# Kernel tuning notes

Measured on AMD Instinct MI355X. Metric: run time of the kernel, lower is better.

Reference implementation:

```python
import jax, jax.numpy as jnp
from jax import lax
import numpy as np

D_MODEL = 1024
BATCH = 32
SEQ = 2048
DEPTH = 2

GRID_W = 64
CTX_LEN = 256
HEAD_DIM = 64
N_HEADS_TOTAL = D_MODEL // HEAD_DIM
A_GROUPS = N_HEADS_TOTAL // 4
NA_HEADS = N_HEADS_TOTAL // 4
SW_Q_HEADS = N_HEADS_TOTAL - A_GROUPS - NA_HEADS
SW_KV_HEADS = max(1, SW_Q_HEADS // 4)
SW_GROUP = SW_Q_HEADS // SW_KV_HEADS
A_WIDTH = A_GROUPS * HEAD_DIM
NA_WIDTH = NA_HEADS * HEAD_DIM
SW_Q_WIDTH = SW_Q_HEADS * HEAD_DIM
SW_KV_WIDTH = SW_KV_HEADS * HEAD_DIM
MIX_WIDTH = A_WIDTH + NA_WIDTH + SW_Q_WIDTH
PROJ_WIDTHS = (A_WIDTH, A_WIDTH, NA_WIDTH, NA_WIDTH, NA_WIDTH, SW_Q_WIDTH, SW_KV_WIDTH, SW_KV_WIDTH)
IN_WIDTH = sum(PROJ_WIDTHS)
CHUNK = 128
NA_ROWS = 8
NA_COLS = 16
SW_WINDOW = 128
SW_BLOCK = 128
ROPE_BASE = 10000.0
ROPE_HALF = HEAD_DIM // 2
ROPE_FREQS = ROPE_HALF // 2
D_FF = 4 * D_MODEL
DEEPNORM_ALPHA = (2 * DEPTH) ** 0.25
DEEPNORM_BETA = (8 * DEPTH) ** -0.25
LN_EPS = 1e-5
NEG_INF = -1e30


def layer_norm(x, g, b):
    xf = x.astype(jnp.float32)
    mu = jnp.mean(xf, axis=-1, keepdims=True)
    var = jnp.mean(jnp.square(xf - mu), axis=-1, keepdims=True)
    return ((xf - mu) * lax.rsqrt(var + LN_EPS)).astype(x.dtype) * g + b


def modulate(x, shift, scale):
    return x * (1.0 + scale) + shift


def post_norm_residual(x, y, g, b):
    return layer_norm(DEEPNORM_ALPHA * x + y, g, b)


def split_projection(p):
    idx = [int(i) for i in np.cumsum(PROJ_WIDTHS)[:-1]]
    return jnp.split(p, idx, axis=-1)


def to_heads(t, n):
    b, l, _ = t.shape
    return t.reshape(b, l, n, HEAD_DIM).transpose(0, 2, 1, 3)


def to_gqa_q(t):
    b, l, _ = t.shape
    return t.reshape(b, l, SW_KV_HEADS, SW_GROUP, HEAD_DIM).transpose(0, 2, 3, 1, 4)


def merge_heads(t):
    b, h, l, d = t.shape
    return t.transpose(0, 2, 1, 3).reshape(b, l, h * d)


def merge_gqa(t):
    b, kv, g, l, d = t.shape
    return t.transpose(0, 3, 1, 2, 4).reshape(b, l, kv * g * d)


def _rotate(t, ang):
    t1, t2 = jnp.split(t, 2, axis=-1)
    cos, sin = jnp.cos(ang), jnp.sin(ang)
    return jnp.concatenate([t1 * cos - t2 * sin, t1 * sin + t2 * cos], axis=-1)


def axial_rope(t, row_pos, col_pos):
    inv_freq = ROPE_BASE ** (-jnp.arange(ROPE_FREQS, dtype=jnp.float32) / ROPE_FREQS)
    ang_r = row_pos.astype(jnp.float32)[:, None] * inv_freq
    ang_c = col_pos.astype(jnp.float32)[:, None] * inv_freq
    tf = t.astype(jnp.float32)
    out = jnp.concatenate([_rotate(tf[..., :ROPE_HALF], ang_r), _rotate(tf[..., ROPE_HALF:], ang_c)], axis=-1)
    return out.astype(t.dtype)


def attn_probs(scores, sink=None):
    parts = [s.astype(jnp.float32) for s in scores]
    if sink is not None:
        parts.append(jnp.broadcast_to(sink.astype(jnp.float32), parts[0].shape[:-1] + (1,)))
    p = jax.nn.softmax(jnp.concatenate(parts, axis=-1), axis=-1)
    sizes = [s.shape[-1] for s in scores]
    idx = [int(i) for i in np.cumsum(sizes)[:-1]]
    return jnp.split(p[..., :sum(sizes)], idx, axis=-1)


def gmlp_chunk_mix(u, v, ln_g, ln_b, w_s, b_s):
    b, l, _ = v.shape
    v = layer_norm(v, ln_g, ln_b).reshape(b, l // CHUNK, CHUNK, A_GROUPS, HEAD_DIM)
    mixed = jnp.einsum('gij,bnjgc->bnigc', w_s, v) + b_s.T[None, None, :, :, None]
    return u * mixed.reshape(b, l, A_WIDTH)


def ctx_self_attention(q, k, v, sink):
    s = jnp.einsum('bkgqd,bkcd->bkgqc', q, k) * (HEAD_DIM ** -0.5)
    (p,) = attn_probs([s], sink)
    return jnp.einsum('bkgqc,bkcd->bkgqd', p.astype(v.dtype), v)


def neighbourhood_attention(q, k, v, kc, vc, rpb):
    b, h, s, d = q.shape
    rows = s // GRID_W
    win_r = min(NA_ROWS, rows)
    qg = q.reshape(b, h, rows, GRID_W, d)
    kg = k.reshape(b, h, rows, GRID_W, d)
    vg = v.reshape(b, h, rows, GRID_W, d)
    cq = jnp.arange(GRID_W)
    cs = jnp.clip(cq - NA_COLS // 2, 0, GRID_W - NA_COLS)
    col_ok = (cq[None, :] >= cs[:, None]) & (cq[None, :] < cs[:, None] + NA_COLS)
    dc = jnp.clip(cq[None, :] - cq[:, None], -(NA_COLS - 1), NA_COLS - 1) + NA_COLS - 1
    rpb_col = rpb[:, :, dc]
    mask = jnp.tile(col_ok, (1, win_r))
    scale = HEAD_DIM ** -0.5

    def one_row(args):
        q_r, r = args
        rs = jnp.clip(r - win_r // 2, 0, rows - win_r)
        k_r = lax.dynamic_slice_in_dim(kg, rs, win_r, axis=2).reshape(b, h, win_r * GRID_W, d)
        v_r = lax.dynamic_slice_in_dim(vg, rs, win_r, axis=2).reshape(b, h, win_r * GRID_W, d)
        dr = rs + jnp.arange(win_r) - r + NA_ROWS - 1
        bias = jnp.take(rpb_col, dr, axis=1).transpose(0, 2, 1, 3).reshape(h, GRID_W, win_r * GRID_W)
        s_loc = jnp.einsum('bhqd,bhkd->bhqk', q_r, k_r).astype(jnp.float32) * scale + bias.astype(jnp.float32)
        s_loc = jnp.where(mask, s_loc, NEG_INF)
        s_ctx = jnp.einsum('bhqd,bhcd->bhqc', q_r, kc) * scale
        p_loc, p_ctx = attn_probs([s_loc, s_ctx])
        return (jnp.einsum('bhqk,bhkd->bhqd', p_loc.astype(v.dtype), v_r)
                + jnp.einsum('bhqc,bhcd->bhqd', p_ctx.astype(v.dtype), vc))

    out = lax.map(one_row, (jnp.moveaxis(qg, 2, 0), jnp.arange(rows)))
    return jnp.moveaxis(out, 0, 2).reshape(b, h, s, d)


def sliding_window_attention(q, k, v, kc, vc, sink):
    b, kv, g, s, d = q.shape
    nb = s // SW_BLOCK
    pad = ((0, 0), (0, 0), (SW_BLOCK, SW_BLOCK), (0, 0))
    kp = jnp.pad(k, pad).reshape(b, kv, nb + 2, SW_BLOCK, d)
    vp = jnp.pad(v, pad).reshape(b, kv, nb + 2, SW_BLOCK, d)
    band = lambda t: jnp.concatenate([t[:, :, :-2], t[:, :, 1:-1], t[:, :, 2:]], axis=3)
    kb, vb = band(kp), band(vp)
    qb = q.reshape(b, kv, g, nb, SW_BLOCK, d)
    k_rel = jnp.arange(3 * SW_BLOCK) - SW_BLOCK
    band_ok = jnp.abs(k_rel[None, :] - jnp.arange(SW_BLOCK)[:, None]) <= SW_WINDOW
    scale = HEAD_DIM ** -0.5

    def one_block(args):
        q_i, k_i, v_i, i = args
        k_abs = i * SW_BLOCK + k_rel
        ok = band_ok & ((k_abs >= 0) & (k_abs < s))[None, :]
        s_loc = jnp.einsum('bkgqd,bknd->bkgqn', q_i, k_i).astype(jnp.float32) * scale
        s_loc = jnp.where(ok, s_loc, NEG_INF)
        s_ctx = jnp.einsum('bkgqd,bkcd->bkgqc', q_i, kc) * scale
        p_loc, p_ctx = attn_probs([s_loc, s_ctx], sink)
        return (jnp.einsum('bkgqn,bknd->bkgqd', p_loc.astype(v.dtype), v_i)
                + jnp.einsum('bkgqc,bkcd->bkgqd', p_ctx.astype(v.dtype), vc))

    out = lax.map(one_block, (jnp.moveaxis(qb, 3, 0), jnp.moveaxis(kb, 2, 0), jnp.moveaxis(vb, 2, 0), jnp.arange(nb)))
    return jnp.moveaxis(out, 0, 3).reshape(b, kv, g, s, d)


def squared_relu_mlp(h, w1, w2):
    return jnp.square(jax.nn.relu(h @ w1)) @ w2


def trunk_layer(x, xc, c, c_ctx, w_mod, b_mod, w_in, a_ln_g, a_ln_b, a_ws, a_bs, na_rpb, sw_sink,
                w_out, ln1_g, ln1_b, w1, w2, ln2_g, ln2_b, update_ctx):
    s = x.shape[1]
    pos = jnp.arange(s)
    row_pos, col_pos = pos // GRID_W, pos % GRID_W
    mod = jax.nn.silu(c) @ w_mod + b_mod
    mod_c = jax.nn.silu(c_ctx)[None] @ w_mod + b_mod
    sh1, sc1, g1, sh2, sc2, g2 = [m[:, None, :] for m in jnp.split(mod, 6, axis=-1)]
    sh1c, sc1c, g1c, sh2c, sc2c, g2c = [m[:, None, :] for m in jnp.split(mod_c, 6, axis=-1)]

    a_u, a_v, na_q, na_k, na_v, sw_q, sw_k, sw_v = split_projection(modulate(x, sh1, sc1) @ w_in)
    ca_u, ca_v, cna_q, cna_k, cna_v, csw_q, csw_k, csw_v = split_projection(modulate(xc, sh1c, sc1c) @ w_in)
    sink = sw_sink.reshape(SW_KV_HEADS, SW_GROUP)[None, :, :, None, None]

    kc_na, vc_na = to_heads(cna_k, NA_HEADS), to_heads(cna_v, NA_HEADS)
    kc_sw, vc_sw = to_heads(csw_k, SW_KV_HEADS), to_heads(csw_v, SW_KV_HEADS)

    y_a = gmlp_chunk_mix(jax.nn.gelu(a_u), jax.nn.gelu(a_v), a_ln_g, a_ln_b, a_ws, a_bs)
    y_na = neighbourhood_attention(to_heads(na_q, NA_HEADS), to_heads(na_k, NA_HEADS), to_heads(na_v, NA_HEADS),
                                   kc_na, vc_na, na_rpb)
    q_sw = axial_rope(to_gqa_q(sw_q), row_pos, col_pos)
    k_sw = axial_rope(to_heads(sw_k, SW_KV_HEADS), row_pos, col_pos)
    y_sw = sliding_window_attention(q_sw, k_sw, to_heads(sw_v, SW_KV_HEADS), kc_sw, vc_sw, sink)
    y = jnp.concatenate([y_a, merge_heads(y_na), merge_gqa(y_sw)], axis=-1) @ w_out
    x_new = post_norm_residual(x, g1 * y, ln1_g, ln1_b)
    x_new = post_norm_residual(x_new, g2 * squared_relu_mlp(modulate(x_new, sh2, sc2), w1, w2), ln2_g, ln2_b)

    if update_ctx:
        yc_a = gmlp_chunk_mix(jax.nn.gelu(ca_u), jax.nn.gelu(ca_v), a_ln_g, a_ln_b, a_ws, a_bs)
        yc_na = ctx_self_attention(to_heads(cna_q, NA_HEADS)[:, :, None], kc_na, vc_na, None)[:, :, 0]
        yc_sw = ctx_self_attention(to_gqa_q(csw_q), kc_sw, vc_sw, sink)
        yc = jnp.concatenate([yc_a, merge_heads(yc_na), merge_gqa(yc_sw)], axis=-1) @ w_out
        xc = post_norm_residual(xc, g1c * yc, ln1_g, ln1_b)
        xc = post_norm_residual(xc, g2c * squared_relu_mlp(modulate(xc, sh2c, sc2c), w1, w2), ln2_g, ln2_b)
    return x_new, xc


def setup_inputs(seed: int = 0) -> dict:
    key = jax.random.key(seed)
    ks = jax.random.split(key, 20)
    n = lambda k, shape: jax.random.normal(k, shape, jnp.float32)
    return {
        'x': n(ks[0], (BATCH, SEQ, D_MODEL)),
        'c': n(ks[1], (BATCH, D_MODEL)),
        'ctx': n(ks[2], (BATCH, CTX_LEN, D_MODEL)),
        'c_ctx': n(ks[3], (D_MODEL,)),
        'w_mod': n(ks[4], (DEPTH, D_MODEL, 6 * D_MODEL)) * D_MODEL ** -0.5,
        'b_mod': n(ks[5], (DEPTH, 6 * D_MODEL)) * 0.02,
        'w_in': n(ks[6], (DEPTH, D_MODEL, IN_WIDTH)) * D_MODEL ** -0.5,
        'a_ln_g': 1.0 + 0.02 * n(ks[7], (DEPTH, A_WIDTH)),
        'a_ln_b': 0.02 * n(ks[8], (DEPTH, A_WIDTH)),
        'a_ws': n(ks[9], (DEPTH, A_GROUPS, CHUNK, CHUNK)) * CHUNK ** -0.5,
        'a_bs': 1.0 + 0.02 * n(ks[10], (DEPTH, A_GROUPS, CHUNK)),
        'na_rpb': 0.1 * n(ks[11], (DEPTH, NA_HEADS, 2 * NA_ROWS - 1, 2 * NA_COLS - 1)),
        'sw_sink': n(ks[12], (DEPTH, SW_Q_HEADS)),
        'w_out': n(ks[13], (DEPTH, MIX_WIDTH, D_MODEL)) * (MIX_WIDTH ** -0.5 * DEEPNORM_BETA),
        'ln1_g': 1.0 + 0.02 * n(ks[14], (DEPTH, D_MODEL)),
        'ln1_b': 0.02 * n(ks[15], (DEPTH, D_MODEL)),
        'w1': n(ks[16], (DEPTH, D_MODEL, D_FF)) * D_MODEL ** -0.5,
# ... rest of the reference not shown
```

## Files before the change

kernel.hip:

```cpp
#include <hip/hip_runtime.h>
#include <hip/hip_cooperative_groups.h>
#include <cstdio>
#include <cstdint>
namespace cg = cooperative_groups;

typedef unsigned short bf16_t;
typedef short bf16x8 __attribute__((ext_vector_type(8)));
typedef short bf16x4 __attribute__((ext_vector_type(4)));
typedef float f32x4 __attribute__((ext_vector_type(4)));
typedef unsigned u32x2 __attribute__((ext_vector_type(2)));
typedef unsigned u32x4 __attribute__((ext_vector_type(4)));
#define LAS __attribute__((address_space(3)))

constexpr int DM = 1024, NB = 32, SEQ = 2048, CTXL = 256, TL = NB * SEQ, TC = NB * CTXL, TT = TL + TC, DFF = 4096, INW = 2048;
constexpr int NTHREADS = 512, NWAVES = 8;
constexpr int LDS_BYTES = 136 * 1024;
constexpr float ALPHA = 1.41421356237f;
constexpr float LOG2E = 1.4426950408889634f;

constexpr size_t OFF_WIN = 0;
constexpr size_t OFF_WOUT = OFF_WIN + 2ull * 2048 * 1024 * 2;
constexpr size_t OFF_W1 = OFF_WOUT + 2ull * 1024 * 1024 * 2;
constexpr size_t OFF_W2 = OFF_W1 + 2ull * 4096 * 1024 * 2;
constexpr size_t OFF_AWS = OFF_W2 + 2ull * 4096 * 1024 * 2;
constexpr size_t OFF_MOD = OFF_AWS + 2ull * 4 * 128 * 128 * 2;
constexpr size_t OFF_ROPE = OFF_MOD + 2ull * 33 * 6144 * 4;
constexpr size_t OFF_BAR = OFF_ROPE + 8192;
constexpr size_t OFF_XZ = OFF_BAR + 256;
constexpr size_t OFF_U = OFF_XZ + (size_t)TT * 1024 * 4;
constexpr size_t WS_END = OFF_U + (size_t)TT * 4096 * 2;
constexpr size_t OFF_P = OFF_U;
constexpr size_t OFF_Y = OFF_P + (size_t)TT * 2048 * 2;
constexpr size_t OFF_VTNA_L = OFF_Y + (size_t)TT * 1024 * 2;
constexpr size_t OFF_VTNA_C = OFF_VTNA_L + (size_t)NB * 4 * 64 * 2048 * 2;
constexpr size_t OFF_VTSW_L = OFF_VTNA_C + (size_t)NB * 4 * 64 * 256 * 2;
constexpr size_t OFF_VTSW_C = OFF_VTSW_L + (size_t)NB * 2 * 64 * 2048 * 2;
static_assert(OFF_VTSW_C + (size_t)NB * 2 * 64 * 256 * 2 <= WS_END, "overlay");

struct Params {
    const float *x, *c, *ctx, *c_ctx, *w_mod, *b_mod, *w_in, *a_ln_g, *a_ln_b, *a_ws, *a_bs, *na_rpb, *sw_sink, *w_out, *ln1_g, *ln1_b, *w1, *w2, *ln2_g, *ln2_b;
    float* out;
    unsigned char* ws;
};

typedef float f32x2 __attribute__((ext_vector_type(2)));
typedef __bf16 bf16v2 __attribute__((ext_vector_type(2)));
__device__ __forceinline__ unsigned cvt_pk_bf16(float lo, float hi) { f32x2 v = {lo, hi}; bf16v2 r = __builtin_convertvector(v, bf16v2); return __builtin_bit_cast(unsigned, r); }
__device__ __forceinline__ float bf2f(unsigned short v) { return __uint_as_float(((unsigned)v) << 16); }
__device__ __forceinline__ float bflo(unsigned v) { return __uint_as_float(v << 16); }
__device__ __forceinline__ float bfhi(unsigned v) { return __uint_as_float(v & 0xffff0000u); }
__device__ __forceinline__ float fexp2(float v) { return __builtin_amdgcn_exp2f(v); }
__device__ __forceinline__ int tid_opaque() { int t = threadIdx.x; asm volatile("" : "+v"(t)); return t; }

__device__ __forceinline__ int lds_off(int r, int c) { return r * 128 + ((c ^ ((r >> 1) & 7)) << 4); }

template <class Epi, bool NRM>
__device__ __forceinline__ void gemm_unit(LAS unsigned char* lds, const bf16_t* __restrict__ uA, const bf16_t* __restrict__ uB, unsigned voff, int K, int nt, const Epi& epi, int pm, int pn, int wr, int wc, int fr, int fq, int wid) {
    f32x4 acc[8][4];
#pragma unroll
    for (int m = 0; m < 8; ++m)
#pragma unroll
        for (int n = 0; n < 4; ++n) acc[m][n] = (f32x4){0.f, 0.f, 0.f, 0.f};
#define GEMM_STAGE(buf, kt_) do { _Pragma("unroll") for (int i_ = 0; i_ < 4; ++i_) { \
        __builtin_amdgcn_global_load_lds((const unsigned*)((const char*)(uA + (size_t)i_ * 64 * K + (size_t)(kt_) * 64) + voff), (LAS unsigned*)(lds + (buf) * 65536 + wid * 1024 + i_ * 8192), 16, 0, 0); \
        __builtin_amdgcn_global_load_lds((const unsigned*)((const char*)(uB + (size_t)i_ * 64 * K + (size_t)(kt_) * 64) + voff), (LAS unsigned*)(lds + (buf) * 65536 + 32768 + wid * 1024 + i_ * 8192), 16, 0, 0); } } while (0)
    GEMM_STAGE(0, 0);
    asm volatile("s_waitcnt vmcnt(0)" ::: "memory");
    __syncthreads();
    for (int kt = 0; kt < nt; ++kt) {
        const int cur = kt & 1;
        if (kt + 1 < nt) GEMM_STAGE(cur ^ 1, kt + 1);
        const LAS unsigned char* la = lds + cur * 65536;
        const LAS unsigned char* lb = la + 32768;
#pragma unroll
        for (int kk = 0; kk < 2; ++kk) {
            bf16x8 bfr[4];
#pragma unroll
            for (int n = 0; n < 4; ++n) bfr[n] = *(const LAS bf16x8*)(lb + lds_off(wc * 64 + n * 16 + fr, kk * 4 + fq));
#pragma unroll
            for (int mh = 0; mh < 2; ++mh) {
                bf16x8 af[4];
#pragma unroll
                for (int m = 0; m < 4; ++m) af[m] = *(const LAS bf16x8*)(la + lds_off(wr * 128 + (mh * 4 + m) * 16 + fr, kk * 4 + fq));
#pragma unroll
                for (int m = 0; m < 4; ++m)
#pragma unroll
                    for (int n = 0; n < 4; ++n) {
                        if (NRM) acc[mh * 4 + m][n] = __builtin_amdgcn_mfma_f32_16x16x32_bf16(af[m], bfr[n], acc[mh * 4 + m][n], 0, 0, 0);
                        else acc[mh * 4 + m][n] = __builtin_amdgcn_mfma_f32_16x16x32_bf16(bfr[n], af[m], acc[mh * 4 + m][n], 0, 0, 0);
                    }
            }
        }
        asm volatile("s_waitcnt vmcnt(0)" ::: "memory");
        __syncthreads();
    }
#undef GEMM_STAGE
    epi.template run<NRM>(acc, pm, pn, wr, wc, fr, fq);
}

template <class Epi>
__device__ __forceinline__ void gemm_phase(LAS unsigned char* lds, const bf16_t* __restrict__ A, const bf16_t* __restrict__ Bt, int M, int N, int K, const Epi& epi) {
    const int tid = tid_opaque(), wid = __builtin_amdgcn_readfirstlane(tid >> 6), lane = tid & 63, wr = wid >> 2, wc = wid & 3, fr = lane & 15, fq = lane >> 4;
    const int nN = N >> 8, total = (M >> 8) * nN, nt = K >> 6;
    const int sr = tid >> 3;
    const unsigned voff = (unsigned)(sr * K + (((lane & 7) ^ ((sr >> 1) & 7)) << 3)) * 2u;
    for (int u = blockIdx.x; u < total; u += gridDim.x) {
        const int pm = u / nN, pn = u - pm * nN;
        const bf16_t* uA = A + (size_t)(pm * 256) * K;
        const bf16_t* uB = Bt + (size_t)(pn * 256) * K;
        if (Epi::HAS_NORMAL && Epi::normal(pn, wc)) gemm_unit<Epi, true>(lds, uA, uB, voff, K, nt, epi, pm, pn, wr, wc, fr, fq, wid);
        else gemm_unit<Epi, false>(lds, uA, uB, voff, K, nt, epi, pm, pn, wr, wc, fr, fq, wid);
    }
}

__device__ __forceinline__ float gelu_tanh(float v) {
    const float u = 0.7978845608028654f * (v + 0.044715f * v * v * v);
    return v / (1.0f + __expf(-2.0f * u));
}

struct EpiIn {
    bf16_t* P; unsigned char* ws; const float* rcos; const float* rsin;
    static constexpr bool HAS_NORMAL = true;
    __device__ static __forceinline__ bool normal(int pn, int wc) { const int cb = pn * 256 + wc * 64; return (cb >= 1024 && cb < 1280) || cb >= 1920; }
    template <bool NRM> __device__ __forceinline__ void run(f32x4 (&acc)[8][4], int pm, int pn, int wr, int wc, int fr, int fq) const {
        const int cb = pn * 256 + wc * 64, row0 = pm * 256 + wr * 128;
        if (NRM) {
            const bool isna = cb < 1280; const int head = isna ? ((cb - 1024) >> 6) : ((cb - 1920) >> 6); const int nh = isna ? 4 : 2;
            const bool latr = row0 < TL;
            const int b = latr ? (row0 >> 11) : ((row0 - TL) >> 8), s0 = latr ? (row0 & 2047) : ((row0 - TL) & 255), stride = latr ? 2048 : 256;
            const size_t off = latr ? (isna ? OFF_VTNA_L : OFF_VTSW_L) : (isna ? OFF_VTNA_C : OFF_VTSW_C);
            bf16_t* base = (bf16_t*)(ws + off) + (size_t)((b * nh + head) * 64) * stride + s0;
#pragma unroll
            for (int m = 0; m < 8; ++m)
#pragma unroll
                for (int n = 0; n < 4; ++n) {
                    u32x2 w; w.x = cvt_pk_bf16(acc[m][n][0], acc[m][n][1]); w.y = cvt_pk_bf16(acc[m][n][2], acc[m][n][3]);
                    *(u32x2*)(base + (size_t)(n * 16 + fr) * stride + m * 16 + fq * 4) = w;
                }
            return;
        }
        const bool lat = row0 < TL;
        const int emode = cb < 512 ? 1 : ((cb >= 1280 && lat) ? 2 : 0);
        const float sc = ((cb >= 512 && cb < 768) || (cb >= 1280 && cb < 1792)) ? 0.125f : 1.0f;
        bf16_t* rowp = P + (size_t)(row0 + fr) * 2048 + cb + 4 * fq;
        int row = row0 + fr; asm volatile("" : "+v"(row));
#pragma unroll
        for (int m = 0; m < 8; ++m) {
            f32x4 v0 = acc[m][0], v1 = acc[m][1], v2 = acc[m][2], v3 = acc[m][3];
            if (emode == 1) {
#pragma unroll
                for (int j = 0; j < 4; ++j) { v0[j] = gelu_tanh(v0[j]); v1[j] = gelu_tanh(v1[j]); v2[j] = gelu_tanh(v2[j]); v3[j] = gelu_tanh(v3[j]); }
            } else if (emode == 2) {
                const int s = row & 2047; const int rp = s >> 6, cp = s & 63;
                const f32x4 c0 = *(const f32x4*)(rcos + rp * 16 + 4 * fq), s0 = *(const f32x4*)(rsin + rp * 16 + 4 * fq);
                const f32x4 c1 = *(const f32x4*)(rcos + cp * 16 + 4 * fq), s1 = *(const f32x4*)(rsin + cp * 16 + 4 * fq);
                const f32x4 a0 = v0, a1 = v1, a2 = v2, a3 = v3;
                v0 = a0 * c0 - a1 * s0; v1 = a0 * s0 + a1 * c0;
                v2 = a2 * c1 - a3 * s1; v3 = a2 * s1 + a3 * c1;
            }
            u32x2 w;
            w.x = cvt_pk_bf16(v0[0] * sc, v0[1] * sc); w.y = cvt_pk_bf16(v0[2] * sc, v0[3] * sc); *(u32x2*)(rowp) = w;
            w.x = cvt_pk_bf16(v1[0] * sc, v1[1] * sc); w.y = cvt_pk_bf16(v1[2] * sc, v1[3] * sc); *(u32x2*)(rowp + 16) = w;
            w.x = cvt_pk_bf16(v2[0] * sc, v2[1] * sc); w.y = cvt_pk_bf16(v2[2] * sc, v2[3] * sc); *(u32x2*)(rowp + 32) = w;
            w.x = cvt_pk_bf16(v3[0] * sc, v3[1] * sc); w.y = cvt_pk_bf16(v3[2] * sc, v3[3] * sc); *(u32x2*)(rowp + 48) = w;
            rowp += 16 * 2048; row += 16;
            asm volatile("" : "+v"(rowp), "+v"(row) :: "memory");
        }
    }
};

struct EpiRes {
    const float* res_lat; const float* res_ctx; const float* g; float* out;
    static constexpr bool HAS_NORMAL = false;
    __device__ static __forceinline__ bool normal(int, int) { return false; }
    template <bool NRM> __device__ __forceinline__ void run(f32x4 (&acc)[8][4], int pm, int pn, int wr, int wc, int fr, int fq) const {
        const int row0 = pm * 256 + wr * 128, cb = pn * 256 + wc * 64 + 4 * fq;
        const int mr = row0 < TL ? (row0 >> 11) : 32;
        const float* gp = g + (size_t)mr * 6144 + cb;
        f32x4 gg[4];
#pragma unroll
        for (int n = 0; n < 4; ++n) gg[n] = *(const f32x4*)(gp + n * 16);
#pragma unroll
        for (int m = 0; m < 8; ++m) {
            const int row = row0 + m * 16 + fr;
            const float* rp = (row < TL ? res_lat + (size_t)row * 1024 : res_ctx + (size_t)(row - TL) * 1024) + cb;
            float* op = out + (size_t)row * 1024 + cb;
#pragma unroll
            for (int n = 0; n < 4; ++n) { const f32x4 r = *(const f32x4*)(rp + n * 16); const f32x4 z = r * ALPHA + gg[n] * acc[m][n]; *(f32x4*)(op + n * 16) = z; }
        }
    }
};

struct EpiRelu2 {
    bf16_t* U;
    static constexpr bool HAS_NORMAL = false;
    __device__ static __forceinline__ bool normal(int, int) { return false; }
    template <bool NRM> __device__ __forceinline__ void run(f32x4 (&acc)[8][4], int pm, int pn, int wr, int wc, int fr, int fq) const {
        const int row0 = pm * 256 + wr * 128, cb = pn * 256 + wc * 64 + 4 * fq;
#pragma unroll
        for (int m = 0; m < 8; ++m) {
            bf16_t* rowp = U + (size_t)(row0 + m * 16 + fr) * 4096 + cb;
#pragma unroll
            for (int n = 0; n < 4; ++n) {
                f32x4 v = acc[m][n];
#pragma unroll
                for (int j = 0; j < 4; ++j) { const float t = fmaxf(v[j], 0.f); v[j] = t * t; }
                u32x2 w; w.x = cvt_pk_bf16(v[0], v[1]); w.y = cvt_pk_bf16(v[2], v[3]);
                *(u32x2*)(rowp + n * 16) = w;
            }
        }
    }
};

__device__ __forceinline__ void transpose_tile(const float* __restrict__ src, bf16_t* __restrict__ dst, int K, int N, int kb, int nb, LAS float* lt) {
    const int tid = tid_opaque();
    { const int n = tid & 63, k0 = tid >> 6;
#pragma unroll
      for (int i = 0; i < 8; ++i) { const int k = k0 + 8 * i; lt[k * 65 + n] = src[(size_t)(kb + k) * N + nb + n]; } }
    __syncthreads();
    { const int kp = tid & 31, n0 = tid >> 5;
#pragma unroll
      for (int i = 0; i < 4; ++i) { const int n = n0 + 16 * i; const unsigned w = cvt_pk_bf16(lt[(2 * kp) * 65 + n], lt[(2 * kp + 1) * 65 + n]); *(unsigned*)(dst + (size_t)(nb + n) * K + kb + 2 * kp) = w; } }
    __syncthreads();
}

__device__ void phase_prologue(const Params& p, LAS unsigned char* lds) {
    const int tid = tid_opaque();
    LAS float* lf = (LAS float*)lds;
    for (int u = blockIdx.x; u < 192; u += gridDim.x) {
        const int l = u / 96, nb = (u % 96) * 64;
        for (int idx = tid; idx < 33 * 1024; idx += NTHREADS) { const int r = idx >> 10, k = idx & 1023; const float v = r < 32 ? p.c[r * 1024 + k] : p.c_ctx[k]; lf[idx] = v / (1.0f + __expf(-v)); }
        __syncthreads();
        const int n = tid & 63, s = __builtin_amdgcn_readfirstlane(tid >> 6);
        float acc[33];
#pragma unroll
        for (int r = 0; r < 33; ++r) acc[r] = 0.f;
        const float* wp = p.w_mod + ((size_t)l * 1024 + s * 128) * 6144 + nb + n;
        for (int k = 0; k < 128; ++k) {
            const float w = wp[(size_t)k * 6144];
            const LAS float* sp = lf + s * 128 + k;
#pragma unroll
            for (int r = 0; r < 33; ++r) acc[r] += sp[r * 1024] * w;
        }
        __syncthreads();
#pragma unroll
// ... 287 lines not shown
}

__device__ __forceinline__ void gsync(unsigned* bar) {
    asm volatile("s_waitcnt vmcnt(0) lgkmcnt(0)" ::: "memory");
    __syncthreads();
    if (threadIdx.x == 0) {
        __builtin_amdgcn_fence(__ATOMIC_RELEASE, "agent");
        asm volatile("s_waitcnt vmcnt(0)" ::: "memory");
        __hip_atomic_fetch_add(bar, 1u, __ATOMIC_RELAXED, __HIP_MEMORY_SCOPE_AGENT);
        while (__hip_atomic_load(bar, __ATOMIC_RELAXED, __HIP_MEMORY_SCOPE_AGENT) < gridDim.x) __builtin_amdgcn_s_sleep(2);
    }
    __syncthreads();
    __builtin_amdgcn_fence(__ATOMIC_ACQUIRE, "agent");
    asm volatile("s_waitcnt vmcnt(0) lgkmcnt(0)" ::: "memory");
}
__global__ void __launch_bounds__(NTHREADS) fwd_megakernel(Params p) {
    extern __shared__ __attribute__((aligned(16))) unsigned char lds_raw[];
    LAS unsigned char* lds = (LAS unsigned char*)lds_raw;
    cg::grid_group grid = cg::this_grid();
    if (!grid.is_valid()) return;
    bf16_t* H = (bf16_t*)p.out;
    float* XZ = (float*)(p.ws + OFF_XZ);
    const float* mod = (const float*)(p.ws + OFF_MOD);
    bf16_t* Pb = (bf16_t*)(p.ws + OFF_P); bf16_t* Yb = (bf16_t*)(p.ws + OFF_Y); bf16_t* Ub = (bf16_t*)(p.ws + OFF_U);

    phase_prologue(p, lds);
    gsync((unsigned*)(p.ws + OFF_BAR) + 0);
    phase_modulate0(p, H);
    gsync((unsigned*)(p.ws + OFF_BAR) + 1);
#pragma unroll 1
    for (int l = 0; l < 2; ++l) {
        const float* modl = mod + (size_t)l * 33 * 6144;
        const int Mres = (l == 1) ? TL : TT;
        {   EpiIn e; e.P = Pb; e.ws = p.ws;
            e.rcos = (const float*)(p.ws + OFF_ROPE); e.rsin = e.rcos + 1024;
            gemm_phase(lds, H, (const bf16_t*)(p.ws + OFF_WIN) + (size_t)l * 2048 * 1024, TT, 2048, 1024, e); }
        gsync((unsigned*)(p.ws + OFF_BAR) + 2 + l * 8);
        phase_mixer(p, lds, l);
        gsync((unsigned*)(p.ws + OFF_BAR) + 3 + l * 8);
        {   EpiRes e; e.res_lat = (l == 0) ? p.x : XZ; e.res_ctx = (l == 0) ? p.ctx : XZ + (size_t)TL * 1024; e.g = modl + 2048; e.out = XZ;
            gemm_phase(lds, Yb, (const bf16_t*)(p.ws + OFF_WOUT) + (size_t)l * 1024 * 1024, Mres, 1024, 1024, e); }
        gsync((unsigned*)(p.ws + OFF_BAR) + 4 + l * 8);
        phase_ln(XZ, Mres, p.ln1_g + l * 1024, p.ln1_b + l * 1024, XZ, nullptr, H, modl, 3072);
        gsync((unsigned*)(p.ws + OFF_BAR) + 5 + l * 8);
        {   EpiRelu2 e; e.U = Ub;
            gemm_phase(lds, H, (const bf16_t*)(p.ws + OFF_W1) + (size_t)l * 4096 * 1024, Mres, 4096, 1024, e); }
        gsync((unsigned*)(p.ws + OFF_BAR) + 6 + l * 8);
        {   EpiRes e; e.res_lat = XZ; e.res_ctx = XZ + (size_t)TL * 1024; e.g = modl + 5120; e.out = XZ;
            gemm_phase(lds, Ub, (const bf16_t*)(p.ws + OFF_W2) + (size_t)l * 1024 * 4096, Mres, 1024, 4096, e); }
        gsync((unsigned*)(p.ws + OFF_BAR) + 7 + l * 8);
        if (l == 0) { phase_ln(XZ, Mres, p.ln2_g, p.ln2_b, XZ, nullptr, H, mod + (size_t)33 * 6144, 0); gsync((unsigned*)(p.ws + OFF_BAR) + 8 + l * 8); }
        else phase_ln(XZ, Mres, p.ln2_g + 1024, p.ln2_b + 1024, nullptr, p.out, nullptr, modl, 0);
    }
}

extern "C" void kernel_launch(void* const* d_in, const int* in_sizes, int n_in, void* d_out, int out_size, void* d_ws, size_t ws_size, hipStream_t stream) {
    static int grid_blocks = 0;
    if (grid_blocks == 0) {
        if (n_in != 20 || out_size != TL * DM || ws_size < WS_END) { fprintf(stderr, "kernel_launch: unexpected shapes (n_in %d, out %d, ws %zu, need %zu)\n", n_in, out_size, ws_size, (size_t)WS_END); grid_blocks = -1; return; }
        int dev = 0, cus = 0, per_cu = 0;
        hipGetDevice(&dev);
        hipDeviceGetAttribute(&cus, hipDeviceAttributeMultiprocessorCount, dev);
        if (hipFuncSetAttribute((const void*)fwd_megakernel, hipFuncAttributeMaxDynamicSharedMemorySize, LDS_BYTES) != hipSuccess) { fprintf(stderr, "kernel_launch: hipFuncSetAttribute failed\n"); grid_blocks = -1; return; }
        if (hipOccupancyMaxActiveBlocksPerMultiprocessor(&per_cu, (const void*)fwd_megakernel, NTHREADS, LDS_BYTES) != hipSuccess || per_cu < 1) { fprintf(stderr, "kernel_launch: occupancy query gave %d\n", per_cu); per_cu = 1; }
        (void)hipGetLastError();
        grid_blocks = cus * per_cu;
    }
    if (grid_blocks < 0) return;
    Params p{};
    const float** f = (const float**)&p;
// ... 8 lines not shown
```

Measured before the change: 6.681 ms.

## Replace megakernel GEMM with pipelined 8-wave scheduler and separate V transpose

Swaps the simple double-buffered 256x256 GEMM loop for a new GEMM with split-half LDS stages, a hand-scheduled interleave of global-to-LDS loads, LDS reads and MFMAs, and wave priority hints. Tile order now follows XCD-aware grouping, and the next tile's first loads are prefetched while the current tile finishes. The transposed V write that used to live in the input-projection epilogue moves to its own phase, which adds an extra grid barrier. The aim is higher MFMA utilisation and better L2 reuse, at the cost of a more fragile barrier and waitcnt schedule plus an added pass over P.

```diff
diff --git a/kernel.hip b/kernel.hip
--- a/kernel.hip
+++ b/kernel.hip
@@ -52,165 +52,278 @@
 __device__ __forceinline__ float fexp2(float v) { return __builtin_amdgcn_exp2f(v); }
 __device__ __forceinline__ int tid_opaque() { int t = threadIdx.x; asm volatile("" : "+v"(t)); return t; }
 
-__device__ __forceinline__ int lds_off(int r, int c) { return r * 128 + ((c ^ ((r >> 1) & 7)) << 4); }
-
-template <class Epi, bool NRM>
-__device__ __forceinline__ void gemm_unit(LAS unsigned char* lds, const bf16_t* __restrict__ uA, const bf16_t* __restrict__ uB, unsigned voff, int K, int nt, const Epi& epi, int pm, int pn, int wr, int wc, int fr, int fq, int wid) {
-    f32x4 acc[8][4];
-#pragma unroll
-    for (int m = 0; m < 8; ++m)
-#pragma unroll
-        for (int n = 0; n < 4; ++n) acc[m][n] = (f32x4){0.f, 0.f, 0.f, 0.f};
-#define GEMM_STAGE(buf, kt_) do { _Pragma("unroll") for (int i_ = 0; i_ < 4; ++i_) { \
-        __builtin_amdgcn_global_load_lds((const unsigned*)((const char*)(uA + (size_t)i_ * 64 * K + (size_t)(kt_) * 64) + voff), (LAS unsigned*)(lds + (buf) * 65536 + wid * 1024 + i_ * 8192), 16, 0, 0); \
-        __builtin_amdgcn_global_load_lds((const unsigned*)((const char*)(uB + (size_t)i_ * 64 * K + (size_t)(kt_) * 64) + voff), (LAS unsigned*)(lds + (buf) * 65536 + 32768 + wid * 1024 + i_ * 8192), 16, 0, 0); } } while (0)
-    GEMM_STAGE(0, 0);
-    asm volatile("s_waitcnt vmcnt(0)" ::: "memory");
-    __syncthreads();
-    for (int kt = 0; kt < nt; ++kt) {
-        const int cur = kt & 1;
-        if (kt + 1 < nt) GEMM_STAGE(cur ^ 1, kt + 1);
-        const LAS unsigned char* la = lds + cur * 65536;
-        const LAS unsigned char* lb = la + 32768;
-#pragma unroll
-        for (int kk = 0; kk < 2; ++kk) {
-            bf16x8 bfr[4];
-#pragma unroll
-            for (int n = 0; n < 4; ++n) bfr[n] = *(const LAS bf16x8*)(lb + lds_off(wc * 64 + n * 16 + fr, kk * 4 + fq));
-#pragma unroll
-            for (int mh = 0; mh < 2; ++mh) {
-                bf16x8 af[4];
-#pragma unroll
-                for (int m = 0; m < 4; ++m) af[m] = *(const LAS bf16x8*)(la + lds_off(wr * 128 + (mh * 4 + m) * 16 + fr, kk * 4 + fq));
+namespace pg8 {
+#define PG8_LAS __attribute__((address_space(3)))
+typedef unsigned short bf16_t;
+typedef short bf16x8 __attribute__((ext_vector_type(8)));
+typedef float f32x4 __attribute__((ext_vector_type(4)));
+typedef unsigned u32x4 __attribute__((ext_vector_type(4)));
+constexpr int BM = 256, BK = 64, HALF = 128, HTB = HALF * BK * 2  , STAGE_BYTES = 8 * HTB, NXCD = 8, WGM = 8;
+
+__host__ __device__ __forceinline__ int lds_byte(int r, int c) { const int st = (r >> 4) * 2 + (c >> 5), rr = r & 15, cc = c & 31, ob = rr * 64 + cc * 2; return st * 1024 + (ob ^ (((ob >> 9) & 1) << 5)); }
+__host__ __device__ __forceinline__ void stage_rc(int b, int& R, int& C) { const int st = b / 1024, sb = b % 1024, swz = sb ^ (((sb >> 9) & 1) << 5); R = (st >> 1) * 16 + swz / 64; C = (st & 1) * 32 + (swz % 64) / 2; }
+__host__ __device__ __forceinline__ int perm32(int rho) { const int n = rho >> 4, i = rho & 15; return 8 * (i >> 2) + 4 * n + (i & 3); }
+
+struct Unit { int pm, pn; };
+struct Gemm { const bf16_t* A; const bf16_t* Bt; int M, N, K; };
+
+struct StaticOrder {
+    int nM, nN, nwg, G, c;
+    __host__ __device__ void init(int M, int N, int G_, int c_) { nM = M / BM; nN = N / BM; nwg = nM * nN; G = G_; c = c_; }
+    __host__ __device__ bool next(int i, Unit& u) const {
+        const long L = (long)i * G + c; if (L >= nwg) return false;
+        int wgid = (int)L; { const int q = nwg / NXCD, r = nwg % NXCD, xcd = wgid % NXCD, off = wgid / NXCD; wgid = (xcd < r ? xcd * (q + 1) : r * (q + 1) + (xcd - r) * q) + off; }
+        const int nig = WGM * nN, gid = wgid / nig, fm = gid * WGM, gsz = (nM - fm) < WGM ? (nM - fm) : WGM;
+        u.pm = fm + ((wgid % nig) % gsz); u.pn = (wgid % nig) / gsz; return true;
+    }
+    __device__ __forceinline__ void a_ready(const Unit&) const {}
+    __device__ __forceinline__ void done(const Unit&) const {}
+};
+template <class Epi, class Sched, bool ALIGN_EPI = false, bool SP2 = false>
+__device__ __forceinline__ void gemm_phase(PG8_LAS unsigned char* lds, const Gemm g, const Sched& S, const Epi& E) {
+    const int tid = tid_opaque(), wid = __builtin_amdgcn_readfirstlane(tid >> 6), lane = tid & 63, wr = wid >> 2, wc = wid & 3, fr = lane & 15, fq = lane >> 4;
+    const int K = g.K, nt = K / BK;
+    unsigned voffA[2], voffB[2];
+#pragma unroll
+    for (int i = 0; i < 2; ++i) { int R, C; stage_rc(tid * 16 + i * 8192, R, C); const int Rb = Epi::PERM ? ((R & ~31) + perm32(R & 31)) : R;
+        voffA[i] = (unsigned)(R * K + C) * 2u; voffB[i] = (unsigned)(Rb * K + C) * 2u; }
+    const size_t kstep = (size_t)(BK * 2);
+    const size_t hstep = (size_t)HALF * K * 2;
+    const size_t tstep = 2 * hstep;
+    const unsigned ldsw = (unsigned)wid * 1024u;
+    const int aoff = lds_byte(wr * 64 + fr, fq * 8), boff = lds_byte(wc * 32 + fr, fq * 8);
+#define PG8_SA(b, h) (((b) * 2 + (h)) * HTB)
+#define PG8_SB(b, h) ((4 + (b) * 2 + (h)) * HTB)
+#define PG8_STAGE(bufoff, gbase, voff) do { _Pragma("unroll") for (int _i = 0; _i < 2; ++_i) \
+        __builtin_amdgcn_global_load_lds((const unsigned*)((const char*)(gbase) + (voff)[_i]), (PG8_LAS unsigned*)(lds + (bufoff) + ldsw + _i * 8192), 16, 0, 0); } while (0)
+#define PG8_LDA(dst, b, h) do { _Pragma("unroll") for (int m = 0; m < 4; ++m) _Pragma("unroll") for (int k = 0; k < 2; ++k) dst[m][k] = *(const PG8_LAS bf16x8*)(lds + PG8_SA(b, h) + aoff + m * 2048 + k * 1024); } while (0)
+#define PG8_LDB(dst, b, h) do { _Pragma("unroll") for (int n = 0; n < 2; ++n) _Pragma("unroll") for (int k = 0; k < 2; ++k) dst[n][k] = *(const PG8_LAS bf16x8*)(lds + PG8_SB(b, h) + boff + n * 2048 + k * 1024); } while (0)
+#define PG8_MMA(ai, bj, At, Bt) do { __builtin_amdgcn_s_setprio(1); _Pragma("unroll") for (int m = 0; m < 4; ++m) _Pragma("unroll") for (int n = 0; n < 2; ++n) _Pragma("unroll") for (int k = 0; k < 2; ++k) \
+        acc[ai][bj][m][n] = __builtin_amdgcn_mfma_f32_16x16x32_bf16(Bt[n][k], At[m][k], acc[ai][bj][m][n], 0, 0, 0); __builtin_amdgcn_s_setprio(0); } while (0)
+#define PG8_WAIT_V(n) asm volatile("s_waitcnt vmcnt(" #n ")" ::: "memory")
+#define PG8_WAIT_L(n) asm volatile("s_waitcnt lgkmcnt(" #n ")" ::: "memory")
+#define PG8_BAR __builtin_amdgcn_s_barrier()
+#define PG8_SCHED __builtin_amdgcn_sched_barrier(0)
+    Unit cur, nxt; int ui = 0;
+    if (!S.next(0, cur)) return;
+    f32x4 acc[2][2][4][2];
+#pragma unroll
+    for (int a = 0; a < 2; ++a)
+#pragma unroll
+        for (int b = 0; b < 2; ++b)
+#pragma unroll
+            for (int m = 0; m < 4; ++m)
+#pragma unroll
+                for (int n = 0; n < 2; ++n) acc[a][b][m][n] = (f32x4){0.f, 0.f, 0.f, 0.f};
+    bf16x8 At[4][2], B0[2][2], B1[2][2];
+    const char* cA = (const char*)g.A + (size_t)cur.pm * tstep; const char* cB = (const char*)g.Bt + (size_t)cur.pn * tstep;
+    S.a_ready(cur);
+    if constexpr (SP2) {
+        PG8_STAGE(PG8_SB(0, 0), cB, voffB); PG8_STAGE(PG8_SB(0, 1), cB + hstep, voffB); PG8_STAGE(PG8_SA(0, 0), cA, voffA); PG8_STAGE(PG8_SA(0, 1), cA + hstep, voffA);
+        if (wr == 1) PG8_BAR;
+        PG8_WAIT_V(2); PG8_BAR;
+        PG8_STAGE(PG8_SB(1, 0), cB + kstep, voffB); PG8_STAGE(PG8_SA(1, 0), cA + kstep, voffA); PG8_STAGE(PG8_SB(1, 1), cB + hstep + kstep, voffB);
+        PG8_WAIT_V(6); PG8_BAR;
+    } else {
+        PG8_STAGE(PG8_SB(0, 0), cB, voffB); PG8_STAGE(PG8_SA(0, 0), cA, voffA); PG8_STAGE(PG8_SB(0, 1), cB + hstep, voffB); PG8_STAGE(PG8_SA(0, 1), cA + hstep, voffA);
+        if (wr == 1) PG8_BAR;
+        PG8_WAIT_V(4); PG8_BAR;
+        PG8_STAGE(PG8_SB(1, 0), cB + kstep, voffB); PG8_STAGE(PG8_SA(1, 0), cA + kstep, voffA); PG8_STAGE(PG8_SB(1, 1), cB + hstep + kstep, voffB);
+        PG8_WAIT_V(6); PG8_BAR;
+    }
+    for (;;) {
+        const bool has_next = S.next(ui + 1, nxt);
+        const char* nA = has_next ? (const char*)g.A + (size_t)nxt.pm * tstep : cA; const char* nB = has_next ? (const char*)g.Bt + (size_t)nxt.pn * tstep : cB;
+        for (int t = 0; t < nt; t += 2) {
+            const bool last = (t == nt - 2);
+            const char* a1 = cA + (size_t)(t + 1) * kstep;
+            const char* a2 = last ? nA : cA + (size_t)(t + 2) * kstep; const char* b2 = last ? nB : cB + (size_t)(t + 2) * kstep;
+            const char* a3 = a2 + kstep; const char* b3 = b2 + kstep;
+            if (last && has_next) S.a_ready(nxt);
+            if constexpr (SP2) {
+            PG8_LDB(B0, 0, 0); PG8_LDB(B1, 0, 1); PG8_SCHED; PG8_LDA(At, 0, 0); PG8_STAGE(PG8_SA(1, 1), a1 + hstep, voffA);
+            PG8_WAIT_V(8); PG8_WAIT_L(0); PG8_BAR; PG8_MMA(0, 0, At, B0); PG8_MMA(0, 1, At, B1); PG8_BAR; PG8_SCHED;
+            PG8_LDA(At, 0, 1); PG8_STAGE(PG8_SB(0, 0), b2, voffB); PG8_STAGE(PG8_SB(0, 1), b2 + hstep, voffB); PG8_STAGE(PG8_SA(0, 0), a2, voffA);
+            PG8_WAIT_V(8); PG8_WAIT_L(0); PG8_BAR; PG8_MMA(1, 0, At, B0); PG8_MMA(1, 1, At, B1); PG8_BAR; PG8_SCHED;
+            PG8_LDB(B0, 1, 0); PG8_LDB(B1, 1, 1); PG8_SCHED; PG8_LDA(At, 1, 0); PG8_STAGE(PG8_SA(0, 1), a2 + hstep, voffA);
+            PG8_WAIT_V(8); PG8_WAIT_L(0); PG8_BAR; PG8_MMA(0, 0, At, B0); PG8_MMA(0, 1, At, B1); PG8_BAR; PG8_SCHED;
+            PG8_LDA(At, 1, 1); PG8_STAGE(PG8_SB(1, 0), b3, voffB); PG8_STAGE(PG8_SB(1, 1), b3 + hstep, voffB); PG8_STAGE(PG8_SA(1, 0), a3, voffA);
+            PG8_WAIT_V(8); PG8_WAIT_L(0); PG8_BAR; PG8_MMA(1, 0, At, B0); PG8_MMA(1, 1, At, B1); PG8_BAR; PG8_SCHED;
+            } else {
+            PG8_LDB(B0, 0, 0); PG8_SCHED; PG8_LDA(At, 0, 0); PG8_STAGE(PG8_SA(1, 1), a1 + hstep, voffA);
+            PG8_WAIT_L(8); PG8_BAR; PG8_WAIT_L(0); PG8_MMA(0, 0, At, B0); PG8_BAR; PG8_SCHED;
+            PG8_LDB(B1, 0, 1); PG8_STAGE(PG8_SB(0, 0), b2, voffB);
+            PG8_BAR; PG8_WAIT_L(0); PG8_MMA(0, 1, At, B1); PG8_BAR;
+            PG8_LDA(At, 0, 1); PG8_STAGE(PG8_SA(0, 0), a2, voffA);
+            PG8_BAR; PG8_WAIT_L(0); PG8_MMA(1, 0, At, B0); PG8_BAR; PG8_SCHED;
+            PG8_STAGE(PG8_SB(0, 1), b2 + hstep, voffB);
+            PG8_WAIT_V(6); PG8_BAR; PG8_MMA(1, 1, At, B1); PG8_BAR;
+            PG8_LDB(B0, 1, 0); PG8_SCHED; PG8_LDA(At, 1, 0); PG8_STAGE(PG8_SA(0, 1), a2 + hstep, voffA);
+            PG8_WAIT_L(8); PG8_BAR; PG8_WAIT_L(0); PG8_MMA(0, 0, At, B0); PG8_BAR; PG8_SCHED;
+            PG8_LDB(B1, 1, 1); PG8_STAGE(PG8_SB(1, 0), b3, voffB);
+            PG8_BAR; PG8_WAIT_L(0); PG8_MMA(0, 1, At, B1); PG8_BAR;
+            PG8_LDA(At, 1, 1); PG8_STAGE(PG8_SA(1, 0), a3, voffA);
+            PG8_BAR; PG8_WAIT_L(0); PG8_MMA(1, 0, At, B0); PG8_BAR; PG8_SCHED;
+            PG8_STAGE(PG8_SB(1, 1), b3 + hstep, voffB);
+            PG8_WAIT_V(6); PG8_BAR; PG8_MMA(1, 1, At, B1); PG8_BAR;
+            }
+        }
+        if constexpr (ALIGN_EPI) { if (wr == 0) PG8_BAR; }
+        if constexpr (!Epi::AFTER_DRAIN) { E(acc, cur, wr, wc, fr, fq); S.done(cur); }
+        if (!has_next) break;
+#pragma unroll
+        for (int a = 0; a < 2; ++a)
+#pragma unroll
+            for (int b = 0; b < 2; ++b)
 #pragma unroll
                 for (int m = 0; m < 4; ++m)
 #pragma unroll
-                    for (int n = 0; n < 4; ++n) {
-                        if (NRM) acc[mh * 4 + m][n] = __builtin_amdgcn_mfma_f32_16x16x32_bf16(af[m], bfr[n], acc[mh * 4 + m][n], 0, 0, 0);
-                        else acc[mh * 4 + m][n] = __builtin_amdgcn_mfma_f32_16x16x32_bf16(bfr[n], af[m], acc[mh * 4 + m][n], 0, 0, 0);
-                    }
-            }
-        }
-        asm volatile("s_waitcnt vmcnt(0)" ::: "memory");
-        __syncthreads();
-    }
-#undef GEMM_STAGE
-    epi.template run<NRM>(acc, pm, pn, wr, wc, fr, fq);
-}
-
-template <class Epi>
-__device__ __forceinline__ void gemm_phase(LAS unsigned char* lds, const bf16_t* __restrict__ A, const bf16_t* __restrict__ Bt, int M, int N, int K, const Epi& epi) {
-    const int tid = tid_opaque(), wid = __builtin_amdgcn_readfirstlane(tid >> 6), lane = tid & 63, wr = wid >> 2, wc = wid & 3, fr = lane & 15, fq = lane >> 4;
-    const int nN = N >> 8, total = (M >> 8) * nN, nt = K >> 6;
-    const int sr = tid >> 3;
-    const unsigned voff = (unsigned)(sr * K + (((lane & 7) ^ ((sr >> 1) & 7)) << 3)) * 2u;
-    for (int u = blockIdx.x; u < total; u += gridDim.x) {
-        const int pm = u / nN, pn = u - pm * nN;
-        const bf16_t* uA = A + (size_t)(pm * 256) * K;
-        const bf16_t* uB = Bt + (size_t)(pn * 256) * K;
-        if (Epi::HAS_NORMAL && Epi::normal(pn, wc)) gemm_unit<Epi, true>(lds, uA, uB, voff, K, nt, epi, pm, pn, wr, wc, fr, fq, wid);
-        else gemm_unit<Epi, false>(lds, uA, uB, voff, K, nt, epi, pm, pn, wr, wc, fr, fq, wid);
-    }
-}
-
+                    for (int n = 0; n < 2; ++n) acc[a][b][m][n] = (f32x4){0.f, 0.f, 0.f, 0.f};
+        cur = nxt; cA = nA; cB = nB; ++ui;
+        if constexpr (ALIGN_EPI) { if (wr == 1) PG8_BAR; }
+    }
+    PG8_WAIT_V(0);
+    if constexpr (!ALIGN_EPI) { if (wr == 0) PG8_BAR; }
+    PG8_BAR;
+    if constexpr (Epi::AFTER_DRAIN) { E.fused(acc, cur, wr, wc, fr, fq, lds, wid, lane); S.done(cur); }
+#undef PG8_SA
+#undef PG8_SB
+#undef PG8_STAGE
+#undef PG8_LDA
+#undef PG8_LDB
+#undef PG8_MMA
+#undef PG8_WAIT_V
+#undef PG8_WAIT_L
+#undef PG8_BAR
+#undef PG8_SCHED
+}
+}
+
+using pg8::Unit;
 __device__ __forceinline__ float gelu_tanh(float v) {
     const float u = 0.7978845608028654f * (v + 0.044715f * v * v * v);
     return v / (1.0f + __expf(-2.0f * u));
 }
 
 struct EpiIn {
-    bf16_t* P; unsigned char* ws; const float* rcos; const float* rsin;
-    static constexpr bool HAS_NORMAL = true;
-    __device__ static __forceinline__ bool normal(int pn, int wc) { const int cb = pn * 256 + wc * 64; return (cb >= 1024 && cb < 1280) || cb >= 1920; }
-    template <bool NRM> __device__ __forceinline__ void run(f32x4 (&acc)[8][4], int pm, int pn, int wr, int wc, int fr, int fq) const {
-        const int cb = pn * 256 + wc * 64, row0 = pm * 256 + wr * 128;
-        if (NRM) {
-            const bool isna = cb < 1280; const int head = isna ? ((cb - 1024) >> 6) : ((cb - 1920) >> 6); const int nh = isna ? 4 : 2;
-            const bool latr = row0 < TL;
-            const int b = latr ? (row0 >> 11) : ((row0 - TL) >> 8), s0 = latr ? (row0 & 2047) : ((row0 - TL) & 255), stride = latr ? 2048 : 256;
-            const size_t off = latr ? (isna ? OFF_VTNA_L : OFF_VTSW_L) : (isna ? OFF_VTNA_C : OFF_VTSW_C);
-            bf16_t* base = (bf16_t*)(ws + off) + (size_t)((b * nh + head) * 64) * stride + s0;
-#pragma unroll
-            for (int m = 0; m < 8; ++m)
-#pragma unroll
-                for (int n = 0; n < 4; ++n) {
-                    u32x2 w; w.x = cvt_pk_bf16(acc[m][n][0], acc[m][n][1]); w.y = cvt_pk_bf16(acc[m][n][2], acc[m][n][3]);
-                    *(u32x2*)(base + (size_t)(n * 16 + fr) * stride + m * 16 + fq * 4) = w;
+    static constexpr bool PERM = false, AFTER_DRAIN = false;
+    bf16_t* P; const float* rcos; const float* rsin;
+    __device__ __forceinline__ void operator()(const f32x4 (&acc)[2][2][4][2], const Unit& u, int wr, int wc, int fr, int fq) const {
+#pragma unroll
+        for (int bj = 0; bj < 2; ++bj) {
+            const int cg = u.pn * 256 + bj * 128 + wc * 32;
+            const bool lat = u.pm * 256 < TL;
+            const int emode = cg < 512 ? 1 : ((cg >= 1280 && cg < 1920 && lat) ? 2 : 0);
+            const float sc = ((cg >= 512 && cg < 768) || (cg >= 1280 && cg < 1792)) ? 0.125f : 1.0f;
+            const bool colrot = (cg & 32) != 0;
+#pragma unroll
+            for (int ai = 0; ai < 2; ++ai)
+#pragma unroll
+                for (int m = 0; m < 4; ++m) {
+                    const int row = u.pm * 256 + ai * 128 + wr * 64 + m * 16 + fr;
+                    f32x4 v0 = acc[ai][bj][m][0], v1 = acc[ai][bj][m][1];
+                    if (emode == 1) {
+#pragma unroll
+                        for (int j = 0; j < 4; ++j) { v0[j] = gelu_tanh(v0[j]); v1[j] = gelu_tanh(v1[j]); }
+                    } else if (emode == 2) {
+                        const int s = row & 2047; const int pos = colrot ? (s & 63) : (s >> 6);
+                        const f32x4 c = *(const f32x4*)(rcos + pos * 16 + 4 * fq), sn = *(const f32x4*)(rsin + pos * 16 + 4 * fq);
+                        const f32x4 a0 = v0, a1 = v1;
+                        v0 = a0 * c - a1 * sn; v1 = a0 * sn + a1 * c;
+                    }
+                    bf16_t* rowp = P + (size_t)row * 2048 + cg + 4 * fq;
+                    u32x2 w;
+                    w.x = cvt_pk_bf16(v0[0] * sc, v0[1] * sc); w.y = cvt_pk_bf16(v0[2] * sc, v0[3] * sc); *(u32x2*)(rowp) = w;
+                    w.x = cvt_pk_bf16(v1[0] * sc, v1[1] * sc); w.y = cvt_pk_bf16(v1[2] * sc, v1[3] * sc); *(u32x2*)(rowp + 16) = w;
                 }
-            return;
-        }
-        const bool lat = row0 < TL;
-        const int emode = cb < 512 ? 1 : ((cb >= 1280 && lat) ? 2 : 0);
-        const float sc = ((cb >= 512 && cb < 768) || (cb >= 1280 && cb < 1792)) ? 0.125f : 1.0f;
-        bf16_t* rowp = P + (size_t)(row0 + fr) * 2048 + cb + 4 * fq;
-        int row = row0 + fr; asm volatile("" : "+v"(row));
-#pragma unroll
-        for (int m = 0; m < 8; ++m) {
-            f32x4 v0 = acc[m][0], v1 = acc[m][1], v2 = acc[m][2], v3 = acc[m][3];
-            if (emode == 1) {
-#pragma unroll
-                for (int j = 0; j < 4; ++j) { v0[j] = gelu_tanh(v0[j]); v1[j] = gelu_tanh(v1[j]); v2[j] = gelu_tanh(v2[j]); v3[j] = gelu_tanh(v3[j]); }
-            } else if (emode == 2) {
-                const int s = row & 2047; const int rp = s >> 6, cp = s & 63;
-                const f32x4 c0 = *(const f32x4*)(rcos + rp * 16 + 4 * fq), s0 = *(const f32x4*)(rsin + rp * 16 + 4 * fq);
-                const f32x4 c1 = *(const f32x4*)(rcos + cp * 16 + 4 * fq), s1 = *(const f32x4*)(rsin + cp * 16 + 4 * fq);
-                const f32x4 a0 = v0, a1 = v1, a2 = v2, a3 = v3;
-                v0 = a0 * c0 - a1 * s0; v1 = a0 * s0 + a1 * c0;
-                v2 = a2 * c1 - a3 * s1; v3 = a2 * s1 + a3 * c1;
+        }
+    }
+};
+
+struct EpiRes {
+    static constexpr bool PERM = false, AFTER_DRAIN = false;
+    const float* res_lat; const float* res_ctx; const float* g; float* out;
+    __device__ __forceinline__ void operator()(const f32x4 (&acc)[2][2][4][2], const Unit& u, int wr, int wc, int fr, int fq) const {
+        const int rowt = u.pm * 256;
+        const int mr = rowt < TL ? (rowt >> 11) : 32;
+        const int c0 = u.pn * 256 + wc * 32 + 4 * fq;
+        const float* gp = g + (size_t)mr * 6144 + c0;
+        f32x4 gg[2][2];
+#pragma unroll
+        for (int bj = 0; bj < 2; ++bj)
+#pragma unroll
+            for (int n = 0; n < 2; ++n) gg[bj][n] = *(const f32x4*)(gp + bj * 128 + n * 16);
+        const float* rbase = rowt < TL ? res_lat + (size_t)rowt * 1024 : res_ctx + (size_t)(rowt - TL) * 1024;
+#pragma unroll
+        for (int ai = 0; ai < 2; ++ai)
+#pragma unroll
+            for (int m = 0; m < 4; ++m) {
+                const int rl = ai * 128 + wr * 64 + m * 16 + fr;
+                const float* rp = rbase + (size_t)rl * 1024 + c0;
+                float* op = out + (size_t)(rowt + rl) * 1024 + c0;
+#pragma unroll
+                for (int bj = 0; bj < 2; ++bj)
+#pragma unroll
+                    for (int n = 0; n < 2; ++n) { const f32x4 r = *(const f32x4*)(rp + bj * 128 + n * 16); *(f32x4*)(op + bj * 128 + n * 16) = r * ALPHA + gg[bj][n] * acc[ai][bj][m][n]; }
             }
-            u32x2 w;
-            w.x = cvt_pk_bf16(v0[0] * sc, v0[1] * sc); w.y = cvt_pk_bf16(v0[2] * sc, v0[3] * sc); *(u32x2*)(rowp) = w;
-            w.x = cvt_pk_bf16(v1[0] * sc, v1[1] * sc); w.y = cvt_pk_bf16(v1[2] * sc, v1[3] * sc); *(u32x2*)(rowp + 16) = w;
-            w.x = cvt_pk_bf16(v2[0] * sc, v2[1] * sc); w.y = cvt_pk_bf16(v2[2] * sc, v2[3] * sc); *(u32x2*)(rowp + 32) = w;
-            w.x = cvt_pk_bf16(v3[0] * sc, v3[1] * sc); w.y = cvt_pk_bf16(v3[2] * sc, v3[3] * sc); *(u32x2*)(rowp + 48) = w;
-            rowp += 16 * 2048; row += 16;
-            asm volatile("" : "+v"(rowp), "+v"(row) :: "memory");
-        }
     }
 };
 
-struct EpiRes {
-    const float* res_lat; const float* res_ctx; const float* g; float* out;
-    static constexpr bool HAS_NORMAL = false;
-    __device__ static __forceinline__ bool normal(int, int) { return false; }
-    template <bool NRM> __device__ __forceinline__ void run(f32x4 (&acc)[8][4], int pm, int pn, int wr, int wc, int fr, int fq) const {
-        const int row0 = pm * 256 + wr * 128, cb = pn * 256 + wc * 64 + 4 * fq;
-        const int mr = row0 < TL ? (row0 >> 11) : 32;
-        const float* gp = g + (size_t)mr * 6144 + cb;
-        f32x4 gg[4];
-#pragma unroll
-        for (int n = 0; n < 4; ++n) gg[n] = *(const f32x4*)(gp + n * 16);
-#pragma unroll
-        for (int m = 0; m < 8; ++m) {
-            const int row = row0 + m * 16 + fr;
-            const float* rp = (row < TL ? res_lat + (size_t)row * 1024 : res_ctx + (size_t)(row - TL) * 1024) + cb;
-            float* op = out + (size_t)row * 1024 + cb;
-#pragma unroll
-            for (int n = 0; n < 4; ++n) { const f32x4 r = *(const f32x4*)(rp + n * 16); const f32x4 z = r * ALPHA + gg[n] * acc[m][n]; *(f32x4*)(op + n * 16) = z; }
-        }
+struct EpiRelu2 {
+    static constexpr bool PERM = true, AFTER_DRAIN = false;
+    bf16_t* U;
+    __device__ __forceinline__ void operator()(const f32x4 (&acc)[2][2][4][2], const Unit& u, int wr, int wc, int fr, int fq) const {
+        const int c0 = u.pn * 256 + wc * 32 + 8 * fq;
+#pragma unroll
+        for (int ai = 0; ai < 2; ++ai)
+#pragma unroll
+            for (int m = 0; m < 4; ++m) {
+                bf16_t* rowp = U + (size_t)(u.pm * 256 + ai * 128 + wr * 64 + m * 16 + fr) * 4096 + c0;
+#pragma unroll
+                for (int bj = 0; bj < 2; ++bj) {
+                    f32x4 v0 = acc[ai][bj][m][0], v1 = acc[ai][bj][m][1];
+#pragma unroll
+                    for (int j = 0; j < 4; ++j) { const float t0 = fmaxf(v0[j], 0.f), t1 = fmaxf(v1[j], 0.f); v0[j] = t0 * t0; v1[j] = t1 * t1; }
+                    u32x4 w; w.x = cvt_pk_bf16(v0[0], v0[1]); w.y = cvt_pk_bf16(v0[2], v0[3]); w.z = cvt_pk_bf16(v1[0], v1[1]); w.w = cvt_pk_bf16(v1[2], v1[3]);
+                    *(u32x4*)(rowp + bj * 128) = w;
+                }
+            }
     }
 };
 
-struct EpiRelu2 {
-    bf16_t* U;
-    static constexpr bool HAS_NORMAL = false;
-    __device__ static __forceinline__ bool normal(int, int) { return false; }
-    template <bool NRM> __device__ __forceinline__ void run(f32x4 (&acc)[8][4], int pm, int pn, int wr, int wc, int fr, int fq) const {
-        const int row0 = pm * 256 + wr * 128, cb = pn * 256 + wc * 64 + 4 * fq;
-#pragma unroll
-        for (int m = 0; m < 8; ++m) {
-            bf16_t* rowp = U + (size_t)(row0 + m * 16 + fr) * 4096 + cb;
-#pragma unroll
-            for (int n = 0; n < 4; ++n) {
-                f32x4 v = acc[m][n];
-#pragma unroll
-                for (int j = 0; j < 4; ++j) { const float t = fmaxf(v[j], 0.f); v[j] = t * t; }
-                u32x2 w; w.x = cvt_pk_bf16(v[0], v[1]); w.y = cvt_pk_bf16(v[2], v[3]);
-                *(u32x2*)(rowp + n * 16) = w;
-            }
-        }
-    }
-};
+template <class Epi>
+__device__ __forceinline__ void gemm_phase(LAS unsigned char* lds, const bf16_t* A, const bf16_t* Bt, int M, int N, int K, const Epi& epi) {
+    pg8::Gemm g; g.A = A; g.Bt = Bt; g.M = M; g.N = N; g.K = K;
+    pg8::StaticOrder so; so.init(M, N, (int)gridDim.x, (int)blockIdx.x);
+    pg8::gemm_phase<Epi, pg8::StaticOrder, true, true>(lds, g, so, epi);
+}
+
+__device__ void phase_vtrans(const Params& p, LAS unsigned char* lds) {
+    const int tid = tid_opaque(); const int lane = tid & 63, wid = __builtin_amdgcn_readfirstlane(tid >> 6);
+    LAS bf16_t* sl = (LAS bf16_t*)(lds + wid * 9216);
+    const bf16_t* P = (const bf16_t*)(p.ws + OFF_P);
+    for (int u = blockIdx.x * NWAVES + wid; u < 6144 + 768; u += gridDim.x * NWAVES) {
+        int b, hd, tile, row0, stride;
+        if (u < 6144) { tile = u & 31; hd = (u >> 5) % 6; b = u / 192; row0 = b * 2048 + tile * 64; stride = 2048; }
+        else { const int v = u - 6144; tile = v & 3; hd = (v >> 2) % 6; b = v / 24; row0 = TL + b * 256 + tile * 64; stride = 256; }
+        const int vcol = hd < 4 ? 1024 + hd * 64 : 1920 + (hd - 4) * 64;
+        const size_t off = u < 6144 ? (hd < 4 ? OFF_VTNA_L : OFF_VTSW_L) : (hd < 4 ? OFF_VTNA_C : OFF_VTSW_C);
+        const int hh = hd < 4 ? (b * 4 + hd) : (b * 2 + hd - 4);
+        bf16_t* dst = (bf16_t*)(p.ws + off) + (size_t)(hh * 64) * stride + tile * 64;
+        const bf16_t* src = P + (size_t)(row0 + lane) * 2048 + vcol;
+#pragma unroll
+        for (int i = 0; i < 8; ++i) *(LAS u32x4*)(sl + lane * 72 + i * 8) = *(const u32x4*)(src + i * 8);
+        asm volatile("s_waitcnt vmcnt(0) lgkmcnt(0)" ::: "memory");
+#pragma unroll
+        for (int i = 0; i < 8; ++i) {
+            u32x4 w;
+#pragma unroll
+            for (int e = 0; e < 4; ++e) { const unsigned lo = sl[(i * 8 + 2 * e) * 72 + lane], hi = sl[(i * 8 + 2 * e + 1) * 72 + lane]; w[e] = lo | (hi << 16); }
+            *(u32x4*)(dst + (size_t)lane * stride + i * 8) = w;
+        }
+        asm volatile("s_waitcnt lgkmcnt(0)" ::: "memory");
+    }
+}
 
 __device__ __forceinline__ void transpose_tile(const float* __restrict__ src, bf16_t* __restrict__ dst, int K, int N, int kb, int nb, LAS float* lt) {
     const int tid = tid_opaque();
@@ -564,10 +677,12 @@
     for (int l = 0; l < 2; ++l) {
         const float* modl = mod + (size_t)l * 33 * 6144;
         const int Mres = (l == 1) ? TL : TT;
-        {   EpiIn e; e.P = Pb; e.ws = p.ws;
+        {   EpiIn e; e.P = Pb;
             e.rcos = (const float*)(p.ws + OFF_ROPE); e.rsin = e.rcos + 1024;
             gemm_phase(lds, H, (const bf16_t*)(p.ws + OFF_WIN) + (size_t)l * 2048 * 1024, TT, 2048, 1024, e); }
         gsync((unsigned*)(p.ws + OFF_BAR) + 2 + l * 8);
+        phase_vtrans(p, lds);
+        gsync((unsigned*)(p.ws + OFF_BAR) + 9 + l * 8);
         phase_mixer(p, lds, l);
         gsync((unsigned*)(p.ws + OFF_BAR) + 3 + l * 8);
         {   EpiRes e; e.res_lat = (l == 0) ? p.x : XZ; e.res_ctx = (l == 0) ? p.ctx : XZ + (size_t)TL * 1024; e.g = modl + 2048; e.out = XZ;
```

After: 5.691 ms. 14.8% less time.
